# Kernel tuning notes

Measured on AMD Instinct MI355X. Metric: run time of the kernel, lower is better.

The kernel has to match this reference:

```python
"""Hybrid bidirectional encoder layer (parallel head groups, Hymba-style).

Per layer (sandwich RMSNorm around every sub-layer, Conformer macaron FFNs):
  x = x + 0.5 * post1(SwiGLU_1(pre1(x)))
  h = pre_mix(x); z = h @ w_in           (one combined input projection)
     z -> [pool channels | q | k | v]
     mixer A: multi-scale centred pooling (windows 2,4,8,16), minus token,
              per-group linear map, per-channel scale      -> (B,S,POOL_DIM)
     mixer B: dilated sliding-window attention, 3 head groups with
              (window, dilation) = (128,1),(512,4),(2048,16), ALiBi bias,
              group outputs weighted by their softmax denominators
                                                            -> (B,S,ATTN_DIM)
  x = x + post_mix(concat(A, B) @ w_out)
  x = x + 0.5 * post2(SwiGLU_2(pre2(x)))
Input x: (BATCH, SEQ, D_MODEL) float32; output: (BATCH, SEQ, D_MODEL).
All per-layer weights carry a leading DEPTH axis.
"""
import math
import jax, jax.numpy as jnp
from jax import lax
import numpy as np

D_MODEL = 1024
BATCH = 8
SEQ = 8192
DEPTH = 1

HEAD_DIM = 64
POOL_WINDOWS = (2, 4, 8, 16)
POOL_GROUP_DIM = D_MODEL // 16
POOL_DIM = len(POOL_WINDOWS) * POOL_GROUP_DIM
ATTN_GROUPS = ((128, 1), (512, 4), (2048, 16))
N_ATTN_HEADS = (D_MODEL - POOL_DIM) // HEAD_DIM
HEADS_PER_GROUP = N_ATTN_HEADS // len(ATTN_GROUPS)
ATTN_DIM = N_ATTN_HEADS * HEAD_DIM
D_MIX = POOL_DIM + ATTN_DIM
D_IN = POOL_DIM + 3 * ATTN_DIM
D_FF = 64 * int(math.ceil(8 * D_MODEL / (3 * 64)))
RMS_EPS = 1e-6


def alibi_slopes():
    s = np.array([2.0 ** (-8.0 * (i + 1) / N_ATTN_HEADS) for i in range(N_ATTN_HEADS)], np.float32)
    return jnp.asarray(s)


def rmsnorm(x, g):
    xf = x.astype(jnp.float32)
    y = xf * lax.rsqrt(jnp.mean(xf * xf, axis=-1, keepdims=True) + RMS_EPS)
    return (y * g.astype(jnp.float32)).astype(x.dtype)


def swiglu(h, w_gate, w_up, w_down):
    return (jax.nn.silu(h @ w_gate) * (h @ w_up)) @ w_down


def pool_mixer(u, w_lin, scale):
    """u: (B,S,POOL_DIM). Centred mean over [t - w/2, t + w/2) (boundary-clipped,
    divided by actual count) minus the token, per-group linear, per-channel scale."""
    B, S, _ = u.shape
    G = len(POOL_WINDOWS)
    uf = u.astype(jnp.float32).reshape(B, S, G, POOL_GROUP_DIM)
    csum = jnp.concatenate([jnp.zeros((B, 1, G, POOL_GROUP_DIM), jnp.float32),
                            jnp.cumsum(uf, axis=1)], axis=1)
    t = jnp.arange(S)
    outs = []
    for g, w in enumerate(POOL_WINDOWS):
        lo = jnp.clip(t - w // 2, 0, S)
        hi = jnp.clip(t - w // 2 + w, 0, S)
        cg = csum[:, :, g]
        win_sum = jnp.take(cg, hi, axis=1) - jnp.take(cg, lo, axis=1)
        mean = win_sum / (hi - lo).astype(jnp.float32)[None, :, None]
        outs.append(mean - uf[:, :, g])
    y = jnp.stack(outs, axis=2).astype(u.dtype)
    y = jnp.einsum('bsgc,gce->bsge', y, w_lin)
    return y.reshape(B, S, POOL_DIM) * scale


def dilated_window_attention(q, k, v, window, dilation, slopes):
    """q,k,v: (B,S,H,Dh). Each query t attends to t + j*dilation for
    |j| <= (window/2)/dilation (both sides, plus itself), keys gathered by stride
    via the residue-class reshape; banded blocks of size n_side. ALiBi bias
    -m_h * |t - s|. Returns normalised output (B,S,H,Dh) and log-denominator (B,S,H)."""
    B, S, H, Dh = q.shape
    n_side = (window // 2) // dilation
    blk = n_side
    L = S // dilation
    nb = -(-L // blk)
    Lp = nb * blk

    def to_sub(a):
        return a.reshape(B, L, dilation, H, Dh).transpose(0, 2, 1, 3, 4).reshape(B * dilation, L, H, Dh)

    def windows(a):
        a = jnp.pad(to_sub(a), ((0, 0), (blk, Lp - L + blk), (0, 0), (0, 0)))
        a = a.reshape(-1, nb + 2, blk, H, Dh)
        return jnp.concatenate([a[:, :-2], a[:, 1:-1], a[:, 2:]], axis=2)

    qs = jnp.pad(to_sub(q), ((0, 0), (0, Lp - L), (0, 0), (0, 0))).reshape(-1, nb, blk, H, Dh)
    kw, vw = windows(k), windows(v)

    rel = jnp.arange(3 * blk)[None, :] - blk - jnp.arange(blk)[:, None]
    key_idx = (jnp.arange(nb)[:, None] - 1) * blk + jnp.arange(3 * blk)[None, :]
    valid = (jnp.abs(rel) <= n_side)[None] & ((key_idx >= 0) & (key_idx < L))[:, None, :]
    dist = (jnp.abs(rel) * dilation).astype(jnp.float32)
    bias = -slopes.astype(jnp.float32)[:, None, None] * dist[None]

    s = jnp.einsum('znqhd,znkhd->znhqk', qs, kw).astype(jnp.float32) * (Dh ** -0.5)
    s = jnp.where(valid[None, :, None], s + bias[None, None], -jnp.inf)
    m = jnp.max(s, axis=-1, keepdims=True)
    p = jnp.exp(s - m)
    den = jnp.sum(p, axis=-1)
    o = jnp.einsum('znhqk,znkhd->znqhd', p, vw.astype(jnp.float32))
    den_t = jnp.swapaxes(den, 2, 3)
    o = o / den_t[..., None]
    lse = jnp.swapaxes(m[..., 0], 2, 3) + jnp.log(den_t)

    def from_sub(a):
        a = a.reshape((B, dilation, Lp) + a.shape[3:])[:, :, :L]
        a = jnp.swapaxes(a, 1, 2)
        return a.reshape((B, S) + a.shape[3:])

    return from_sub(o), from_sub(lse)


def attention_mixer(q, k, v):
    """q,k,v: (B,S,N_ATTN_HEADS,HEAD_DIM) -> (B,S,ATTN_DIM)."""
    B, S = q.shape[:2]
    slopes = alibi_slopes()
    outs, lses = [], []
    for gi, (window, dilation) in enumerate(ATTN_GROUPS):
        hs = slice(gi * HEADS_PER_GROUP, (gi + 1) * HEADS_PER_GROUP)
        o, lse = dilated_window_attention(q[:, :, hs], k[:, :, hs], v[:, :, hs],
                                          window, dilation, slopes[hs])
        outs.append(o)
        lses.append(lse)
    alpha = jax.nn.softmax(jnp.stack(lses, axis=0), axis=0)
    o = jnp.concatenate([outs[g] * alpha[g][..., None] for g in range(len(ATTN_GROUPS))], axis=2)
    return o.reshape(B, S, ATTN_DIM).astype(q.dtype)


def setup_inputs(seed: int = 0) -> dict:
    key = jax.random.key(seed)
    ks = jax.random.split(key, 20)
    f32 = jnp.float32

    def nrm(k, shape, fan_in):
        return jax.random.normal(k, shape, f32) * (fan_in ** -0.5)

    def gain(k, n):
        return 1.0 + 0.02 * jax.random.normal(k, (DEPTH, n), f32)

    return {
        "x": jax.random.normal(ks[0], (BATCH, SEQ, D_MODEL), f32),
        "g_ffn1_pre": gain(ks[1], D_MODEL),
        "w1_gate": nrm(ks[2], (DEPTH, D_MODEL, D_FF), D_MODEL),
        "w1_up": nrm(ks[3], (DEPTH, D_MODEL, D_FF), D_MODEL),
        "w1_down": nrm(ks[4], (DEPTH, D_FF, D_MODEL), D_FF),
        "g_ffn1_post": gain(ks[5], D_MODEL),
        "g_mix_pre": gain(ks[6], D_MODEL),
        "w_in": nrm(ks[7], (DEPTH, D_MODEL, D_IN), D_MODEL),
        "w_pool_lin": nrm(ks[8], (DEPTH, len(POOL_WINDOWS), POOL_GROUP_DIM, POOL_GROUP_DIM), POOL_GROUP_DIM),
        "pool_scale": gain(ks[9], POOL_DIM),
        "w_out": nrm(ks[10], (DEPTH, D_MIX, D_MODEL), D_MIX),
        "g_mix_post": gain(ks[11], D_MODEL),
        "g_ffn2_pre": gain(ks[12], D_MODEL),
        "w2_gate": nrm(ks[13], (DEPTH, D_MODEL, D_FF), D_MODEL),
        "w2_up": nrm(ks[14], (DEPTH, D_MODEL, D_FF), D_MODEL),
        "w2_down": nrm(ks[15], (DEPTH, D_FF, D_MODEL), D_FF),
        "g_ffn2_post": gain(ks[16], D_MODEL),
    }


def reference(x, g_ffn1_pre, w1_gate, w1_up, w1_down, g_ffn1_post, g_mix_pre, w_in,
              w_pool_lin, pool_scale, w_out, g_mix_post, g_ffn2_pre, w2_gate, w2_up,
              w2_down, g_ffn2_post):
    B, S, _ = x.shape
    for l in range(DEPTH):
        x = x + 0.5 * rmsnorm(swiglu(rmsnorm(x, g_ffn1_pre[l]), w1_gate[l], w1_up[l], w1_down[l]),
                              g_ffn1_post[l])
        h = rmsnorm(x, g_mix_pre[l])
        z = h @ w_in[l]
        u = z[..., :POOL_DIM]
        qkv = z[..., POOL_DIM:].reshape(B, S, 3, N_ATTN_HEADS, HEAD_DIM)
        a_pool = pool_mixer(u, w_pool_lin[l], pool_scale[l])
        a_attn = attention_mixer(qkv[:, :, 0], qkv[:, :, 1], qkv[:, :, 2])
        mix = jnp.concatenate([a_pool.astype(x.dtype), a_attn.astype(x.dtype)], axis=-1) @ w_out[l]
        x = x + rmsnorm(mix, g_mix_post[l])
        x = x + 0.5 * rmsnorm(swiglu(rmsnorm(x, g_ffn2_pre[l]), w2_gate[l], w2_up[l], w2_down[l]),
                              g_ffn2_post[l])
    return x
```

## Files before the change

kernel.hip:

```cpp
#include <hip/hip_runtime.h>
#include <hip/hip_cooperative_groups.h>
#include <cstdio>
#include <cstdint>
namespace cg = cooperative_groups;

#define LAS __attribute__((address_space(3)))
typedef unsigned short bf16_t;
typedef short bf16x8 __attribute__((ext_vector_type(8)));
typedef short s16x4 __attribute__((ext_vector_type(4)));
typedef float f32x4 __attribute__((ext_vector_type(4)));
typedef float f32x2 __attribute__((ext_vector_type(2)));
typedef unsigned u32x4 __attribute__((ext_vector_type(4)));
typedef unsigned u32x2 __attribute__((ext_vector_type(2)));
typedef __bf16 bf16v2 __attribute__((ext_vector_type(2)));

constexpr int BATCH = 8, SEQ = 8192, DM = 1024, MROWS = BATCH * SEQ;
constexpr int DFF = 2752, DFFP = 2816;
constexpr int NGU = 2 * DFFP;
constexpr int DIN = 2560, NHEAD = 12;
constexpr int QOFF = 256, KOFF_Z = 1024, VOFF_Z = 1792;
constexpr float RMS_EPS = 1e-6f;

constexpr size_t MiB = 1u << 20;
constexpr size_t WS_WGU1 = 0, WS_WD1 = 12 * MiB, WS_WIN = 18 * MiB, WS_WOUT = 24 * MiB, WS_WGU2 = 26 * MiB, WS_WD2 = 38 * MiB, WS_WLT = 44 * MiB;
constexpr size_t WS_LSE = 45 * MiB;
constexpr size_t WS_H = 64 * MiB;
constexpr size_t WS_Y = 192 * MiB;
constexpr size_t WS_A = 320 * MiB;
constexpr size_t WS_END = 672 * MiB;
static_assert((size_t)NGU * DM * 2 <= 12 * MiB && (size_t)DM * DFFP * 2 <= 6 * MiB && (size_t)DIN * DM * 2 <= 6 * MiB, "weight map");

__device__ __forceinline__ unsigned pk_bf16(float lo, float hi) { f32x2 v = {lo, hi}; bf16v2 c = __builtin_convertvector(v, bf16v2); return __builtin_bit_cast(unsigned, c); }
__device__ __forceinline__ float bf_lo(unsigned u) { return __uint_as_float(u << 16); }
__device__ __forceinline__ float bf_hi(unsigned u) { return __uint_as_float(u & 0xffff0000u); }
__device__ __forceinline__ float wave_sum(float v) {
#pragma unroll
    for (int o = 1; o < 64; o <<= 1) v += __shfl_xor(v, o);
    return v;
}

namespace pg8 {
constexpr int BM = 256, BK = 64, HALF = 128, HTB = HALF * BK * 2, STAGE_BYTES = 8 * HTB, NXCD = 8, WGM = 8;
__host__ __device__ __forceinline__ int lds_byte(int r, int c) { const int st = (r >> 4) * 2 + (c >> 5), rr = r & 15, cc = c & 31, ob = rr * 64 + cc * 2; return st * 1024 + (ob ^ (((ob >> 9) & 1) << 5)); }
__host__ __device__ __forceinline__ void stage_rc(int b, int& R, int& C) { const int st = b / 1024, sb = b % 1024, swz = sb ^ (((sb >> 9) & 1) << 5); R = (st >> 1) * 16 + swz / 64; C = (st & 1) * 32 + (swz % 64) / 2; }
__host__ __device__ __forceinline__ int perm32(int rho) { const int n = rho >> 4, i = rho & 15; return 8 * (i >> 2) + 4 * n + (i & 3); }

struct Unit { int pm, pn; };
struct Gemm { const bf16_t* A; const bf16_t* Bt; int M, N, K; };

struct StaticOrder {
    int nM, nN, nwg, G, c;
    __host__ __device__ void init(int M, int N, int G_, int c_) { nM = M / BM; nN = N / BM; nwg = nM * nN; G = G_; c = c_; }
    __host__ __device__ bool next(int i, Unit& u) const {
        const long L = (long)i * G + c; if (L >= nwg) return false;
        int wgid = (int)L; { const int q = nwg / NXCD, r = nwg % NXCD, xcd = wgid % NXCD, off = wgid / NXCD; wgid = (xcd < r ? xcd * (q + 1) : r * (q + 1) + (xcd - r) * q) + off; }
        const int nig = WGM * nN, gid = wgid / nig, fm = gid * WGM, gsz = (nM - fm) < WGM ? (nM - fm) : WGM;
        u.pm = fm + ((wgid % nig) % gsz); u.pn = (wgid % nig) / gsz; return true;
    }
    __device__ __forceinline__ void a_ready(const Unit&) const {}
    __device__ __forceinline__ void done(const Unit&) const {}
};

constexpr int EPI_PITCH = 144, EPI_WAVE_BYTES = 16 * EPI_PITCH;
struct EpiBf16 {
    static constexpr bool PERM = true, AFTER_DRAIN = false;
    bf16_t* O; int ldc;
    __device__ __forceinline__ void operator()(const f32x4 (&acc)[2][2][4][2], const Unit& u, int wr, int wc, int fr, int fq, LAS unsigned char* stg) const {
        const int lane = fr + 16 * fq, r4 = lane >> 2, c4 = lane & 3;
        bf16_t* base = O + (size_t)(u.pm * BM + wr * 64 + r4) * ldc + u.pn * BM + wc * 32 + c4 * 8;
        LAS unsigned char* wp = stg + fr * EPI_PITCH + fq * 16; const LAS unsigned char* rp = stg + r4 * EPI_PITCH + c4 * 16;
#pragma unroll
        for (int ai = 0; ai < 2; ++ai)
#pragma unroll
            for (int m = 0; m < 4; ++m) {
#pragma unroll
                for (int bj = 0; bj < 2; ++bj) { const f32x4 v0 = acc[ai][bj][m][0], v1 = acc[ai][bj][m][1];
                    u32x4 w; w.x = pk_bf16(v0[0], v0[1]); w.y = pk_bf16(v0[2], v0[3]); w.z = pk_bf16(v1[0], v1[1]); w.w = pk_bf16(v1[2], v1[3]);
                    *(LAS u32x4*)(wp + bj * 64) = w; }
                bf16_t* rowp = base + (size_t)(ai * HALF + m * 16) * ldc;
#pragma unroll
                for (int bj = 0; bj < 2; ++bj) { const u32x4 v = *(const LAS u32x4*)(rp + bj * 64); *(u32x4*)(rowp + bj * HALF) = v; }
            }
    }
};
__device__ __forceinline__ float silu_mul(float g, float u) { const float e = __builtin_amdgcn_exp2f(g * -1.44269504089f); return g * __builtin_amdgcn_rcpf(1.0f + e) * u; }
struct EpiSwiGLU {
    static constexpr bool PERM = true, AFTER_DRAIN = false;
    bf16_t* O; int ldc;
    __device__ __forceinline__ void operator()(const f32x4 (&acc)[2][2][4][2], const Unit& u, int wr, int wc, int fr, int fq, LAS unsigned char* stg) const {
        const int lane = fr + 16 * fq, r4 = lane >> 2, c4 = lane & 3;
        bf16_t* base = O + (size_t)(u.pm * BM + wr * 64 + r4) * ldc + u.pn * HALF + wc * 32 + c4 * 8;
        LAS unsigned char* wp = stg + fr * EPI_PITCH + fq * 16; const LAS unsigned char* rp = stg + r4 * EPI_PITCH + c4 * 16;
#pragma unroll
        for (int ai = 0; ai < 2; ++ai)
#pragma unroll
            for (int mp = 0; mp < 2; ++mp) {
#pragma unroll
                for (int mm = 0; mm < 2; ++mm) { const int m = 2 * mp + mm;
                    const f32x4 g0 = acc[ai][0][m][0], g1 = acc[ai][0][m][1], u0 = acc[ai][1][m][0], u1 = acc[ai][1][m][1];
                    u32x4 w; w.x = pk_bf16(silu_mul(g0[0], u0[0]), silu_mul(g0[1], u0[1])); w.y = pk_bf16(silu_mul(g0[2], u0[2]), silu_mul(g0[3], u0[3]));
                    w.z = pk_bf16(silu_mul(g1[0], u1[0]), silu_mul(g1[1], u1[1])); w.w = pk_bf16(silu_mul(g1[2], u1[2]), silu_mul(g1[3], u1[3]));
                    *(LAS u32x4*)(wp + mm * 64) = w; }
#pragma unroll
                for (int mm = 0; mm < 2; ++mm) { const u32x4 v = *(const LAS u32x4*)(rp + mm * 64); *(u32x4*)(base + (size_t)(ai * HALF + (2 * mp + mm) * 16) * ldc) = v; }
            }
    }
};

template <class Epi, class Sched, bool ALIGN_EPI = false, bool SP2 = false>
__device__ __forceinline__ void gemm_phase(LAS unsigned char* lds, const Gemm g, const Sched& S, const Epi& E) {
    const int tid = threadIdx.x, wid = __builtin_amdgcn_readfirstlane(tid >> 6), lane = tid & 63, wr = wid >> 2, wc = wid & 3, fr = lane & 15, fq = lane >> 4;
    const int K = g.K, nt = K / BK;
    unsigned voffA[2], voffB[2];
#pragma unroll
    for (int i = 0; i < 2; ++i) { int R, C; stage_rc(tid * 16 + i * 8192, R, C); const int Rb = Epi::PERM ? ((R & ~31) + perm32(R & 31)) : R;
        voffA[i] = (unsigned)(R * K + C) * 2u; voffB[i] = (unsigned)(Rb * K + C) * 2u; }
    const size_t kstep = (size_t)(BK * 2);
    const size_t hstep = (size_t)HALF * K * 2;
    const size_t tstep = 2 * hstep;
    const unsigned ldsw = (unsigned)wid * 1024u;
    const int aoff = lds_byte(wr * 64 + fr, fq * 8), boff = lds_byte(wc * 32 + fr, fq * 8);
#define PG8_SA(b, h) (((b) * 2 + (h)) * HTB)
#define PG8_SB(b, h) ((4 + (b) * 2 + (h)) * HTB)
#define PG8_STAGE(bufoff, gbase, voff) do { _Pragma("unroll") for (int _i = 0; _i < 2; ++_i) \
        __builtin_amdgcn_global_load_lds((const unsigned*)((const char*)(gbase) + (voff)[_i]), (LAS unsigned*)(lds + (bufoff) + ldsw + _i * 8192), 16, 0, 0); } while (0)
#define PG8_LDA(dst, b, h) do { _Pragma("unroll") for (int m = 0; m < 4; ++m) _Pragma("unroll") for (int k = 0; k < 2; ++k) dst[m][k] = *(const LAS bf16x8*)(lds + PG8_SA(b, h) + aoff + m * 2048 + k * 1024); } while (0)
#define PG8_LDB(dst, b, h) do { _Pragma("unroll") for (int n = 0; n < 2; ++n) _Pragma("unroll") for (int k = 0; k < 2; ++k) dst[n][k] = *(const LAS bf16x8*)(lds + PG8_SB(b, h) + boff + n * 2048 + k * 1024); } while (0)
#define PG8_MMA(ai, bj, At, Bt) do { __builtin_amdgcn_s_setprio(1); _Pragma("unroll") for (int m = 0; m < 4; ++m) _Pragma("unroll") for (int n = 0; n < 2; ++n) _Pragma("unroll") for (int k = 0; k < 2; ++k) \
        acc[ai][bj][m][n] = __builtin_amdgcn_mfma_f32_16x16x32_bf16(Bt[n][k], At[m][k], acc[ai][bj][m][n], 0, 0, 0); __builtin_amdgcn_s_setprio(0); } while (0)
#define PG8_WAIT_V(n) asm volatile("s_waitcnt vmcnt(" #n ")" ::: "memory")
#define PG8_WAIT_L(n) asm volatile("s_waitcnt lgkmcnt(" #n ")" ::: "memory")
#define PG8_BAR __builtin_amdgcn_s_barrier()
#define PG8_SCHED __builtin_amdgcn_sched_barrier(0)
    Unit cur, nxt; int ui = 0;
    if (!S.next(0, cur)) return;
    f32x4 acc[2][2][4][2];
#pragma unroll
    for (int a = 0; a < 2; ++a)
#pragma unroll
        for (int b = 0; b < 2; ++b)
#pragma unroll
            for (int m = 0; m < 4; ++m)
#pragma unroll
                for (int n = 0; n < 2; ++n) acc[a][b][m][n] = (f32x4){0.f, 0.f, 0.f, 0.f};
    bf16x8 At[4][2], B0[2][2], B1[2][2];
    const char* cA = (const char*)g.A + (size_t)cur.pm * tstep; const char* cB = (const char*)g.Bt + (size_t)cur.pn * tstep;
    S.a_ready(cur);
    if constexpr (SP2) {
        PG8_STAGE(PG8_SB(0, 0), cB, voffB); PG8_STAGE(PG8_SB(0, 1), cB + hstep, voffB); PG8_STAGE(PG8_SA(0, 0), cA, voffA); PG8_STAGE(PG8_SA(0, 1), cA + hstep, voffA);
        if (wr == 1) PG8_BAR;
        PG8_WAIT_V(2); PG8_BAR;
        PG8_STAGE(PG8_SB(1, 0), cB + kstep, voffB); PG8_STAGE(PG8_SA(1, 0), cA + kstep, voffA); PG8_STAGE(PG8_SB(1, 1), cB + hstep + kstep, voffB);
        PG8_WAIT_V(6); PG8_BAR;
    } else {
// ... 20 lines not shown
            PG8_LDB(B0, 1, 0); PG8_LDB(B1, 1, 1); PG8_SCHED; PG8_LDA(At, 1, 0); PG8_STAGE(PG8_SA(0, 1), a2 + hstep, voffA);
            PG8_WAIT_V(8); PG8_WAIT_L(0); PG8_BAR; PG8_MMA(0, 0, At, B0); PG8_MMA(0, 1, At, B1); PG8_BAR; PG8_SCHED;
            PG8_LDA(At, 1, 1); PG8_STAGE(PG8_SB(1, 0), b3, voffB); PG8_STAGE(PG8_SB(1, 1), b3 + hstep, voffB); PG8_STAGE(PG8_SA(1, 0), a3, voffA);
            PG8_WAIT_V(8); PG8_WAIT_L(0); PG8_BAR; PG8_MMA(1, 0, At, B0); PG8_MMA(1, 1, At, B1); PG8_BAR; PG8_SCHED;
            } else {
            PG8_LDB(B0, 0, 0); PG8_SCHED; PG8_LDA(At, 0, 0); PG8_STAGE(PG8_SA(1, 1), a1 + hstep, voffA);
            PG8_WAIT_L(8); PG8_BAR; PG8_WAIT_L(0); PG8_MMA(0, 0, At, B0); PG8_BAR; PG8_SCHED;
            PG8_LDB(B1, 0, 1); PG8_STAGE(PG8_SB(0, 0), b2, voffB);
            PG8_BAR; PG8_WAIT_L(0); PG8_MMA(0, 1, At, B1); PG8_BAR;
            PG8_LDA(At, 0, 1); PG8_STAGE(PG8_SA(0, 0), a2, voffA);
            PG8_BAR; PG8_WAIT_L(0); PG8_MMA(1, 0, At, B0); PG8_BAR; PG8_SCHED;
            PG8_STAGE(PG8_SB(0, 1), b2 + hstep, voffB);
            PG8_WAIT_V(6); PG8_BAR; PG8_MMA(1, 1, At, B1); PG8_BAR;
            PG8_LDB(B0, 1, 0); PG8_SCHED; PG8_LDA(At, 1, 0); PG8_STAGE(PG8_SA(0, 1), a2 + hstep, voffA);
            PG8_WAIT_L(8); PG8_BAR; PG8_WAIT_L(0); PG8_MMA(0, 0, At, B0); PG8_BAR; PG8_SCHED;
            PG8_LDB(B1, 1, 1); PG8_STAGE(PG8_SB(1, 0), b3, voffB);
            PG8_BAR; PG8_WAIT_L(0); PG8_MMA(0, 1, At, B1); PG8_BAR;
            PG8_LDA(At, 1, 1); PG8_STAGE(PG8_SA(1, 0), a3, voffA);
            PG8_BAR; PG8_WAIT_L(0); PG8_MMA(1, 0, At, B0); PG8_BAR; PG8_SCHED;
            PG8_STAGE(PG8_SB(1, 1), b3 + hstep, voffB);
            PG8_WAIT_V(6); PG8_BAR; PG8_MMA(1, 1, At, B1); PG8_BAR;
            }
        }
        if constexpr (ALIGN_EPI) { if (wr == 0) PG8_BAR; }
        if constexpr (!Epi::AFTER_DRAIN) { E(acc, cur, wr, wc, fr, fq, lds + STAGE_BYTES + wid * EPI_WAVE_BYTES); S.done(cur); }
        if (!has_next) break;
#pragma unroll
        for (int a = 0; a < 2; ++a)
#pragma unroll
            for (int b = 0; b < 2; ++b)
#pragma unroll
                for (int m = 0; m < 4; ++m)
#pragma unroll
                    for (int n = 0; n < 2; ++n) acc[a][b][m][n] = (f32x4){0.f, 0.f, 0.f, 0.f};
        cur = nxt; cA = nA; cB = nB; ++ui;
        if constexpr (ALIGN_EPI) { if (wr == 1) PG8_BAR; }
    }
    PG8_WAIT_V(0);
    if constexpr (!ALIGN_EPI) { if (wr == 0) PG8_BAR; }
    PG8_BAR;
#undef PG8_SA
#undef PG8_SB
#undef PG8_STAGE
#undef PG8_LDA
#undef PG8_LDB
#undef PG8_MMA
#undef PG8_WAIT_V
#undef PG8_WAIT_L
#undef PG8_BAR
#undef PG8_SCHED
}
}

constexpr int NWAVES = 8, NTHREADS = NWAVES * 64;
constexpr int RING_BYTES = 131072, LDS_BYTES = RING_BYTES + 8 * pg8::EPI_WAVE_BYTES;

__device__ __forceinline__ void transpose_item(const float* W, int N, bf16_t* WT, int ldt, int k0, int n0, int drow0, LAS float* scr, int lane) {
#pragma unroll 8
    for (int i = 0; i < 32; ++i) { const int kk = 2 * i + (lane >> 5); scr[kk * 33 + (lane & 31)] = W[(size_t)(k0 + kk) * N + n0 + (lane & 31)]; }
    asm volatile("s_waitcnt lgkmcnt(0)" ::: "memory");
    const int c = lane & 7;
#pragma unroll
    for (int j = 0; j < 4; ++j) { const int n = (lane >> 3) + 8 * j; const LAS float* s = scr + (8 * c) * 33 + n;
        u32x4 o; o.x = pk_bf16(s[0 * 33], s[1 * 33]); o.y = pk_bf16(s[2 * 33], s[3 * 33]); o.z = pk_bf16(s[4 * 33], s[5 * 33]); o.w = pk_bf16(s[6 * 33], s[7 * 33]);
        *(u32x4*)(WT + (size_t)(drow0 + n) * ldt + k0 + 8 * c) = o; }
    asm volatile("s_waitcnt lgkmcnt(0)" ::: "memory");
}

struct Args { const float* in[17]; float* out; unsigned char* ws; int ph_lo, ph_hi; };

__device__ __forceinline__ void p0_weights(const Args& a, LAS unsigned char* lds, int gw, int NGW, int wave, int lane, int gtid, int NGT) {
    LAS float* scr = (LAS float*)(lds + wave * 16384);
    unsigned char* ws = a.ws;
    constexpr int I_G = (DM / 64) * (DFF / 32);
    constexpr int I_D = (DFF / 64) * (DM / 32);
    constexpr int I_IN = (DM / 64) * (DIN / 32);
    constexpr int I_OUT = (DM / 64) * (DM / 32);
    constexpr int NITEMS = 2 * (2 * I_G + I_D) + I_IN + I_OUT;
    for (int it = gw; it < NITEMS; it += NGW) {
        int r = it;
        bool done = false;
#pragma unroll
        for (int f = 0; f < 2; ++f) {
            if (done) break;
            const float* Wg = a.in[f ? 13 : 2]; const float* Wu = a.in[f ? 14 : 3]; const float* Wd = a.in[f ? 15 : 4];
            bf16_t* WGU = (bf16_t*)(ws + (f ? WS_WGU2 : WS_WGU1)); bf16_t* WD = (bf16_t*)(ws + (f ? WS_WD2 : WS_WD1));
            if (r < 2 * I_G) { const int up = r >= I_G; const int q = up ? r - I_G : r; const int nblk = DFF / 32, kb = q / nblk, nb = q % nblk, n0 = nb * 32;
                transpose_item(up ? Wu : Wg, DFF, WGU, DM, kb * 64, n0, 256 * (n0 >> 7) + (n0 & 127) + (up ? 128 : 0), scr, lane); done = true; break; }
            r -= 2 * I_G;
            if (r < I_D) { const int nblk = DM / 32, kb = r / nblk, nb = r % nblk; transpose_item(Wd, DM, WD, DFFP, kb * 64, nb * 32, nb * 32, scr, lane); done = true; break; }
            r -= I_D;
        }
        if (done) continue;
        if (r < I_IN) { const int nblk = DIN / 32, kb = r / nblk, nb = r % nblk; transpose_item(a.in[7], DIN, (bf16_t*)(ws + WS_WIN), DM, kb * 64, nb * 32, nb * 32, scr, lane); continue; }
        r -= I_IN;
        { const int nblk = DM / 32, kb = r / nblk, nb = r % nblk; transpose_item(a.in[10], DM, (bf16_t*)(ws + WS_WOUT), DM, kb * 64, nb * 32, nb * 32, scr, lane); }
    }
    for (int f = 0; f < 2; ++f) {
        u32x4* WGU = (u32x4*)(ws + (f ? WS_WGU2 : WS_WGU1)); u32x4* WD = (u32x4*)(ws + (f ? WS_WD2 : WS_WD1));
        for (int i = gtid; i < 128 * 128; i += NGT) { const int pr = i >> 7, c = i & 127; const int row = 256 * 21 + (pr < 64 ? 64 + pr : 128 + pr); WGU[(size_t)row * (DM / 8) + c] = (u32x4){0u, 0u, 0u, 0u}; }
        for (int i = gtid; i < 1024 * 8; i += NGT) { const int row = i >> 3, c = i & 7; WD[(size_t)row * (DFFP / 8) + (DFF / 8) + c] = (u32x4){0u, 0u, 0u, 0u}; }
    }
    { bf16_t* wlt = (bf16_t*)(ws + WS_WLT); const float* wl = a.in[8];
      for (int i = gtid; i < 4 * 64 * 64; i += NGT) { const int g = i >> 12, e = (i >> 6) & 63, c = i & 63; wlt[i] = (bf16_t)(pk_bf16(wl[g * 4096 + c * 64 + e], 0.f) & 0xffffu); } }
}

template <bool HAS_Y, bool WRITE_X, bool WRITE_H>
__device__ __forceinline__ void norm_pass(const float* xin, const bf16_t* y, const float* gpost, float coef, float* xout, const float* gnext, bf16_t* hout, int gw, int NGW, int lane) {
    f32x4 gp[4], gn[4];
#pragma unroll
    for (int j = 0; j < 4; ++j) { gp[j] = HAS_Y ? *(const f32x4*)(gpost + 4 * lane + 256 * j) : (f32x4){0.f, 0.f, 0.f, 0.f}; gn[j] = WRITE_H ? *(const f32x4*)(gnext + 4 * lane + 256 * j) : (f32x4){0.f, 0.f, 0.f, 0.f}; }
    f32x4 nv[4]; u32x2 nyr[4];
    if (gw < MROWS) {
        const f32x4* xr = (const f32x4*)(xin + (size_t)gw * DM) + lane;
#pragma unroll
        for (int j = 0; j < 4; ++j) nv[j] = xr[64 * j];
        if constexpr (HAS_Y) { const u32x2* yr = (const u32x2*)(y + (size_t)gw * DM) + lane;
#pragma unroll
            for (int j = 0; j < 4; ++j) nyr[j] = yr[64 * j]; }
    }
    for (int row = gw; row < MROWS; row += NGW) {
        f32x4 v[4]; u32x2 yraw[4];
#pragma unroll
        for (int j = 0; j < 4; ++j) { v[j] = nv[j]; if constexpr (HAS_Y) yraw[j] = nyr[j]; }
        const int nrow = row + NGW;
        if (nrow < MROWS) {
            const f32x4* xr = (const f32x4*)(xin + (size_t)nrow * DM) + lane;
#pragma unroll
            for (int j = 0; j < 4; ++j) nv[j] = xr[64 * j];
            if constexpr (HAS_Y) { const u32x2* yr = (const u32x2*)(y + (size_t)nrow * DM) + lane;
#pragma unroll
                for (int j = 0; j < 4; ++j) nyr[j] = yr[64 * j]; }
        }
        if constexpr (HAS_Y) {
            f32x4 yv[4]; float ss = 0.f;
#pragma unroll
            for (int j = 0; j < 4; ++j) { const u32x2 u = yraw[j]; yv[j] = (f32x4){bf_lo(u.x), bf_hi(u.x), bf_lo(u.y), bf_hi(u.y)}; ss += (yv[j].x * yv[j].x + yv[j].y * yv[j].y) + (yv[j].z * yv[j].z + yv[j].w * yv[j].w); }
            const float r = coef * __builtin_amdgcn_rsqf(wave_sum(ss) * (1.0f / DM) + RMS_EPS);
#pragma unroll
            for (int j = 0; j < 4; ++j) v[j] = v[j] + yv[j] * gp[j] * r;
        }
        if constexpr (WRITE_X) {
            f32x4* xo = (f32x4*)(xout + (size_t)row * DM) + lane;
#pragma unroll
            for (int j = 0; j < 4; ++j) xo[64 * j] = v[j];
        }
        if constexpr (WRITE_H) {
            float ss = 0.f;
#pragma unroll
            for (int j = 0; j < 4; ++j) ss += (v[j].x * v[j].x + v[j].y * v[j].y) + (v[j].z * v[j].z + v[j].w * v[j].w);
            const float r = __builtin_amdgcn_rsqf(wave_sum(ss) * (1.0f / DM) + RMS_EPS);
            u32x2* ho = (u32x2*)(hout + (size_t)row * DM) + lane;
#pragma unroll
            for (int j = 0; j < 4; ++j) { const f32x4 h = v[j] * gn[j] * r; ho[64 * j] = (u32x2){pk_bf16(h.x, h.y), pk_bf16(h.z, h.w)}; }
        }
    }
}

template <int GI>
__device__ __forceinline__ void pool_task(const bf16_t* z, const bf16_t* wlt, const float* pscale, bf16_t* mix, int strip, int lane) {
    constexpr int HW = 1 << GI, WN = 2 * HW;
    const int fr = lane & 15, fq = lane >> 4;
    const int row = strip * 16 + fr, t = row & (SEQ - 1), bbase = row - t;
    const int lo = max(t - HW, 0), hi = min(t + HW, SEQ);
    const float inv = 1.0f / (float)(hi - lo);
    bf16x8 yb[2];
#pragma unroll
    for (int kk = 0; kk < 2; ++kk) {
        const int c0 = GI * 64 + 8 * fq + 32 * kk;
        u32x4 ld[WN];
#pragma unroll
        for (int i = 0; i < WN; ++i) { const int tt = min(max(t - HW + i, 0), SEQ - 1); ld[i] = *(const u32x4*)(z + (size_t)(bbase + tt) * DIN + c0); }
        float s[8];
#pragma unroll
        for (int e = 0; e < 8; ++e) s[e] = 0.f;
#pragma unroll
        for (int i = 0; i < WN; ++i) { const int tt = t - HW + i; const float mk = (tt >= 0 && tt < SEQ) ? 1.0f : 0.0f; const u32x4 u = ld[i];
            s[0] += mk * bf_lo(u.x); s[1] += mk * bf_hi(u.x); s[2] += mk * bf_lo(u.y); s[3] += mk * bf_hi(u.y); s[4] += mk * bf_lo(u.z); s[5] += mk * bf_hi(u.z); s[6] += mk * bf_lo(u.w); s[7] += mk * bf_hi(u.w); }
        const u32x4 u = ld[HW];
        u32x4 p; p.x = pk_bf16(s[0] * inv - bf_lo(u.x), s[1] * inv - bf_hi(u.x)); p.y = pk_bf16(s[2] * inv - bf_lo(u.y), s[3] * inv - bf_hi(u.y));
        p.z = pk_bf16(s[4] * inv - bf_lo(u.z), s[5] * inv - bf_hi(u.z)); p.w = pk_bf16(s[6] * inv - bf_lo(u.w), s[7] * inv - bf_hi(u.w));
        yb[kk] = __builtin_bit_cast(bf16x8, p);
    }
#pragma unroll
    for (int eb = 0; eb < 4; ++eb) {
        f32x4 acc = {0.f, 0.f, 0.f, 0.f};
#pragma unroll
        for (int kk = 0; kk < 2; ++kk) { const bf16x8 wa = *(const bf16x8*)(wlt + (size_t)GI * 4096 + (16 * eb + fr) * 64 + 8 * fq + 32 * kk);
            acc = __builtin_amdgcn_mfma_f32_16x16x32_bf16(wa, yb[kk], acc, 0, 0, 0); }
        const f32x4 sc = *(const f32x4*)(pscale + GI * 64 + 16 * eb + 4 * fq);
        acc = acc * sc;
        *(u32x2*)(mix + (size_t)row * DM + GI * 64 + 16 * eb + 4 * fq) = (u32x2){pk_bf16(acc.x, acc.y), pk_bf16(acc.z, acc.w)};
    }
}
__device__ __forceinline__ void pool_phase(const bf16_t* z, const bf16_t* wlt, const float* pscale, bf16_t* mix, int gw, int NGW, int lane) {
    for (int strip = gw; strip < MROWS / 16; strip += NGW) {
        pool_task<0>(z, wlt, pscale, mix, strip, lane); pool_task<1>(z, wlt, pscale, mix, strip, lane);
        pool_task<2>(z, wlt, pscale, mix, strip, lane); pool_task<3>(z, wlt, pscale, mix, strip, lane);
    }
}

constexpr int AT_PITCH = 144, AT_ROWS = 272, AT_KOFF = 0, AT_VOFF = AT_ROWS * AT_PITCH;
struct AtUnit { int h, dsh, L, n0; size_t rowbase; };
__device__ __forceinline__ AtUnit at_decode(int unit) {
    AtUnit u; const int bh = unit >> 6, j = unit & 63, b = bh / NHEAD; u.h = bh - b * NHEAD; const int g = u.h >> 2;
    u.dsh = 2 * g; u.L = SEQ >> u.dsh;
    const int r = j >> (6 - u.dsh), c = j & ((64 >> u.dsh) - 1); u.n0 = c * 128; u.rowbase = (size_t)b * SEQ + r; return u;
}
__device__ __forceinline__ void at_fetch(const bf16_t* z, const AtUnit& u, int tid, int w, int fr, int fq, u32x4 (&kv)[4], u32x4 (&vv)[4], bf16x8 (&qf)[2]) {
// ... 56 lines not shown
#pragma unroll
        for (int db = 0; db < 4; ++db) o[db] = (f32x4){0.f, 0.f, 0.f, 0.f};
        const int tq = (lane & 15) >> 2, tp = lane & 3;
#pragma unroll
        for (int cc = 0; cc < 5; ++cc) {
            u32x4 pp; pp.x = pk_bf16(s[2 * cc][0], s[2 * cc][1]); pp.y = pk_bf16(s[2 * cc][2], s[2 * cc][3]);
            if (cc < 4) { pp.z = pk_bf16(s[2 * cc + 1][0], s[2 * cc + 1][1]); pp.w = pk_bf16(s[2 * cc + 1][2], s[2 * cc + 1][3]); } else { pp.z = 0u; pp.w = 0u; }
            const bf16x8 pb = __builtin_bit_cast(bf16x8, pp);
            const LAS unsigned char* vp = lds + AT_VOFF + (16 * w + 32 * cc + 4 * fq + tq) * AT_PITCH + 8 * tp;
#pragma unroll
            for (int db = 0; db < 4; ++db) {
                const s16x4 v0 = __builtin_amdgcn_ds_read_tr16_b64_v4i16((LAS s16x4*)(vp + 32 * db));
                const s16x4 v1 = __builtin_amdgcn_ds_read_tr16_b64_v4i16((LAS s16x4*)(vp + 16 * AT_PITCH + 32 * db));
                const bf16x8 va = {v0[0], v0[1], v0[2], v0[3], v1[0], v1[1], v1[2], v1[3]};
                o[db] = __builtin_amdgcn_mfma_f32_16x16x32_bf16(va, pb, o[db], 0, 0, 0);
            }
        }
        const float inv = 1.0f / sum;
        bf16_t* op = mix + qrow * DM + 256 + h * 64 + 4 * fq;
#pragma unroll
        for (int db = 0; db < 4; ++db) { const f32x4 v = o[db] * inv; *(u32x2*)(op + 16 * db) = (u32x2){pk_bf16(v.x, v.y), pk_bf16(v.z, v.w)}; }
        if (fq == 0) lse[qrow * NHEAD + h] = (mx + __builtin_amdgcn_logf(sum)) * 0.69314718056f;
    }
    __syncthreads();
}

__device__ __forceinline__ void alpha_pass(bf16_t* mix, const float* lse, int gw, int NGW, int lane) {
    const int hg = lane >> 4;
    for (int row = gw; row < MROWS; row += NGW) {
        const float* lr = lse + (size_t)row * NHEAD;
        const float l0 = lr[hg], l1 = lr[4 + hg], l2 = lr[8 + hg];
        const float m = fmaxf(l0, fmaxf(l1, l2));
        const float e0 = __expf(l0 - m), e1 = __expf(l1 - m), e2 = __expf(l2 - m);
        const float inv = 1.0f / (e0 + e1 + e2);
        const float al[3] = {e0 * inv, e1 * inv, e2 * inv};
        u32x2* p = (u32x2*)(mix + (size_t)row * DM + 256) + lane;
#pragma unroll
        for (int i = 0; i < 3; ++i) { const u32x2 u = p[64 * i]; const float a = al[i];
            p[64 * i] = (u32x2){pk_bf16(bf_lo(u.x) * a, bf_hi(u.x) * a), pk_bf16(bf_lo(u.y) * a, bf_hi(u.y) * a)}; }
    }
}

__global__ void __launch_bounds__(NTHREADS, 2) fwd_kernel(Args args) {
    extern __shared__ __attribute__((aligned(16))) unsigned char lds_raw[];
    LAS unsigned char* lds = (LAS unsigned char*)lds_raw;
    cg::grid_group grid = cg::this_grid();
    const int tid = threadIdx.x, lane = tid & 63, wave = __builtin_amdgcn_readfirstlane(tid >> 6);
    const int G = gridDim.x, bid = blockIdx.x;
    const int gw = bid * NWAVES + wave, NGW = G * NWAVES, gtid = bid * NTHREADS + tid, NGT = G * NTHREADS;
    unsigned char* ws = args.ws;
    bf16_t* WGU1 = (bf16_t*)(ws + WS_WGU1); bf16_t* WD1 = (bf16_t*)(ws + WS_WD1); bf16_t* WIN = (bf16_t*)(ws + WS_WIN); bf16_t* WOUT = (bf16_t*)(ws + WS_WOUT);
    bf16_t* WGU2 = (bf16_t*)(ws + WS_WGU2); bf16_t* WD2 = (bf16_t*)(ws + WS_WD2); bf16_t* WLT = (bf16_t*)(ws + WS_WLT);
    float* LSE = (float*)(ws + WS_LSE);
    bf16_t* HB = (bf16_t*)(ws + WS_H); bf16_t* YB = (bf16_t*)(ws + WS_Y); bf16_t* AB = (bf16_t*)(ws + WS_A); bf16_t* ZB = AB;
    const float* x = args.in[0]; float* out = args.out;
    const int lo = args.ph_lo, hi = args.ph_hi;
#define IN(k) (lo <= (k) && (k) < hi)
#define SEAM(k) do { if (IN(k) && IN((k) + 1)) grid.sync(); } while (0)

    if (IN(0)) { p0_weights(args, lds, gw, NGW, wave, lane, gtid, NGT);
        norm_pass<false, false, true>(x, nullptr, nullptr, 0.f, nullptr, args.in[1], HB, gw, NGW, lane); }
    SEAM(0);
    if (IN(1)) { pg8::Gemm g{HB, WGU1, MROWS, NGU, DM}; pg8::StaticOrder S; S.init(MROWS, NGU, G, bid); pg8::EpiSwiGLU E{AB, DFFP};
        pg8::gemm_phase<pg8::EpiSwiGLU, pg8::StaticOrder, true, true>(lds, g, S, E); }
    SEAM(1);
    if (IN(2)) { pg8::Gemm g{AB, WD1, MROWS, DM, DFFP}; pg8::StaticOrder S; S.init(MROWS, DM, G, bid); pg8::EpiBf16 E{YB, DM};
        pg8::gemm_phase<pg8::EpiBf16, pg8::StaticOrder, true, true>(lds, g, S, E); }
    SEAM(2);
    if (IN(3)) norm_pass<true, true, true>(x, YB, args.in[5], 0.5f, out, args.in[6], HB, gw, NGW, lane);
    SEAM(3);
    if (IN(4)) { pg8::Gemm g{HB, WIN, MROWS, DIN, DM}; pg8::StaticOrder S; S.init(MROWS, DIN, G, bid); pg8::EpiBf16 E{ZB, DIN};
        pg8::gemm_phase<pg8::EpiBf16, pg8::StaticOrder, true, true>(lds, g, S, E); }
    SEAM(4);
    if (IN(5)) { pool_phase(ZB, WLT, args.in[9], HB, gw, NGW, lane); attn_phase(lds, ZB, HB, LSE, G, bid, tid); }
    SEAM(5);
    if (IN(6)) alpha_pass(HB, LSE, gw, NGW, lane);
    SEAM(6);
    if (IN(7)) { pg8::Gemm g{HB, WOUT, MROWS, DM, DM}; pg8::StaticOrder S; S.init(MROWS, DM, G, bid); pg8::EpiBf16 E{YB, DM};
        pg8::gemm_phase<pg8::EpiBf16, pg8::StaticOrder, true, true>(lds, g, S, E); }
    SEAM(7);
    if (IN(8)) norm_pass<true, true, true>(out, YB, args.in[11], 1.0f, out, args.in[12], HB, gw, NGW, lane);
    SEAM(8);
    if (IN(9)) { pg8::Gemm g{HB, WGU2, MROWS, NGU, DM}; pg8::StaticOrder S; S.init(MROWS, NGU, G, bid); pg8::EpiSwiGLU E{AB, DFFP};
        pg8::gemm_phase<pg8::EpiSwiGLU, pg8::StaticOrder, true, true>(lds, g, S, E); }
    SEAM(9);
    if (IN(10)) { pg8::Gemm g{AB, WD2, MROWS, DM, DFFP}; pg8::StaticOrder S; S.init(MROWS, DM, G, bid); pg8::EpiBf16 E{YB, DM};
        pg8::gemm_phase<pg8::EpiBf16, pg8::StaticOrder, true, true>(lds, g, S, E); }
    SEAM(10);
    if (IN(11)) norm_pass<true, true, false>(out, YB, args.in[16], 0.5f, out, nullptr, nullptr, gw, NGW, lane);
#undef IN
#undef SEAM
}

constexpr int NPHASES = 12;
#ifndef MK_PER_PHASE
#define MK_PER_PHASE 0
#endif

extern "C" void kernel_launch(void* const* d_in, const int* in_sizes, int n_in, void* d_out, int out_size, void* d_ws, size_t ws_size, hipStream_t stream) {
    static int grid = 0;
    if (grid == 0) {
        if (n_in != 17 || out_size != MROWS * DM || ws_size < WS_END) { fprintf(stderr, "kernel_launch: unexpected shapes (n_in %d out %d ws %zu)\n", n_in, out_size, ws_size); grid = -1; return; }
        int dev = 0, cus = 0, per_cu = 0;
        hipGetDevice(&dev);
        hipDeviceGetAttribute(&cus, hipDeviceAttributeMultiprocessorCount, dev);
        if (hipFuncSetAttribute((const void*)fwd_kernel, hipFuncAttributeMaxDynamicSharedMemorySize, LDS_BYTES) != hipSuccess) { fprintf(stderr, "kernel_launch: hipFuncSetAttribute failed\n"); grid = -1; return; }
        if (hipOccupancyMaxActiveBlocksPerMultiprocessor(&per_cu, (const void*)fwd_kernel, NTHREADS, LDS_BYTES) != hipSuccess || per_cu < 1) { fprintf(stderr, "kernel_launch: occupancy query gave %d\n", per_cu); per_cu = 1; }
        (void)hipGetLastError();
        grid = cus * per_cu;
        fprintf(stderr, "kernel_launch: cus %d per_cu %d grid %d\n", cus, per_cu, grid);
    }
    if (grid < 0) return;
    Args a{};
    for (int i = 0; i < 17; ++i) a.in[i] = (const float*)d_in[i];
    a.out = (float*)d_out; a.ws = (unsigned char*)d_ws;
#if MK_PER_PHASE
    for (int p = 0; p < NPHASES; ++p) { a.ph_lo = p; a.ph_hi = p + 1; hipLaunchKernelGGL(fwd_kernel, dim3(grid), dim3(NTHREADS), LDS_BYTES, stream, a); }
#else
    a.ph_lo = 0; a.ph_hi = NPHASES;
    void* kargs[] = {&a};
    hipError_t e = hipLaunchCooperativeKernel((const void*)fwd_kernel, dim3(grid), dim3(NTHREADS), kargs, LDS_BYTES, stream);
    if (e != hipSuccess) fprintf(stderr, "kernel_launch: cooperative launch failed: %s (grid %d)\n", hipGetErrorString(e), grid);
#endif
}
```

Baseline: 3.172 ms.

## Add hierarchical XCD grid barrier, bf16 residual stream, packed SiLU, batched transpose loads

```diff
diff --git a/kernel.hip b/kernel.hip
--- a/kernel.hip
+++ b/kernel.hip
@@ -23,11 +23,13 @@
 
 constexpr size_t MiB = 1u << 20;
 constexpr size_t WS_WGU1 = 0, WS_WD1 = 12 * MiB, WS_WIN = 18 * MiB, WS_WOUT = 24 * MiB, WS_WGU2 = 26 * MiB, WS_WD2 = 38 * MiB, WS_WLT = 44 * MiB;
+constexpr size_t WS_CTL = 48 * MiB, CTL_BYTES = 16384;
 constexpr size_t WS_LSE = 45 * MiB;
 constexpr size_t WS_H = 64 * MiB;
 constexpr size_t WS_Y = 192 * MiB;
 constexpr size_t WS_A = 320 * MiB;
-constexpr size_t WS_END = 672 * MiB;
+constexpr size_t WS_XB = 672 * MiB;
+constexpr size_t WS_END = 800 * MiB;
 static_assert((size_t)NGU * DM * 2 <= 12 * MiB && (size_t)DM * DFFP * 2 <= 6 * MiB && (size_t)DIN * DM * 2 <= 6 * MiB, "weight map");
 
 __device__ __forceinline__ unsigned pk_bf16(float lo, float hi) { f32x2 v = {lo, hi}; bf16v2 c = __builtin_convertvector(v, bf16v2); return __builtin_bit_cast(unsigned, c); }
@@ -83,7 +85,11 @@
             }
     }
 };
-__device__ __forceinline__ float silu_mul(float g, float u) { const float e = __builtin_amdgcn_exp2f(g * -1.44269504089f); return g * __builtin_amdgcn_rcpf(1.0f + e) * u; }
+__device__ __forceinline__ unsigned silu_mul_pk(float g0, float g1, float u0, float u1) {
+    const f32x2 g = {g0, g1}, u = {u0, u1}; const f32x2 t = g * -1.44269504089f;
+    f32x2 e; e.x = __builtin_amdgcn_exp2f(t.x); e.y = __builtin_amdgcn_exp2f(t.y);
+    const f32x2 d = e + 1.0f; f32x2 r; r.x = __builtin_amdgcn_rcpf(d.x); r.y = __builtin_amdgcn_rcpf(d.y);
+    const f32x2 o = (g * u) * r; return pk_bf16(o.x, o.y); }
 struct EpiSwiGLU {
     static constexpr bool PERM = true, AFTER_DRAIN = false;
     bf16_t* O; int ldc;
@@ -98,8 +104,8 @@
 #pragma unroll
                 for (int mm = 0; mm < 2; ++mm) { const int m = 2 * mp + mm;
                     const f32x4 g0 = acc[ai][0][m][0], g1 = acc[ai][0][m][1], u0 = acc[ai][1][m][0], u1 = acc[ai][1][m][1];
-                    u32x4 w; w.x = pk_bf16(silu_mul(g0[0], u0[0]), silu_mul(g0[1], u0[1])); w.y = pk_bf16(silu_mul(g0[2], u0[2]), silu_mul(g0[3], u0[3]));
-                    w.z = pk_bf16(silu_mul(g1[0], u1[0]), silu_mul(g1[1], u1[1])); w.w = pk_bf16(silu_mul(g1[2], u1[2]), silu_mul(g1[3], u1[3]));
+                    u32x4 w; w.x = silu_mul_pk(g0[0], g0[1], u0[0], u0[1]); w.y = silu_mul_pk(g0[2], g0[3], u0[2], u0[3]);
+                    w.z = silu_mul_pk(g1[0], g1[1], u1[0], u1[1]); w.w = silu_mul_pk(g1[2], g1[3], u1[2], u1[3]);
                     *(LAS u32x4*)(wp + mm * 64) = w; }
 #pragma unroll
                 for (int mm = 0; mm < 2; ++mm) { const u32x4 v = *(const LAS u32x4*)(rp + mm * 64); *(u32x4*)(base + (size_t)(ai * HALF + (2 * mp + mm) * 16) * ldc) = v; }
@@ -226,12 +232,83 @@
 }
 }
 
+#define XB_TMO      128
+#define XB_XCNT(j)  (256  + 64 * (j))
+#define XB_XSUB(j)  (1280 + 64 * (j))
+#define XB_XGEN(j)  (2304 + 64 * (j))
+#define XB_TOP      3328
+#define XB_TOPGEN   3392
+#define XCD_BAR_WORDS 3456
+#define XB_SPIN_CAP (1u << 18)
+
+__device__ __forceinline__ unsigned xb_ld(unsigned* p)              { return __hip_atomic_load(p, __ATOMIC_RELAXED, __HIP_MEMORY_SCOPE_AGENT); }
+__device__ __forceinline__ unsigned xb_add(unsigned* p, unsigned v) { return __hip_atomic_fetch_add(p, v, __ATOMIC_RELAXED, __HIP_MEMORY_SCOPE_AGENT); }
+__device__ __forceinline__ unsigned xb_xcc_id() { return (unsigned)__builtin_amdgcn_s_getreg((3 << 11) | 20) & 0xFu; }
+#define XB_SPIN(cond, bar) do { unsigned _sp = 0; while (cond) { __builtin_amdgcn_s_sleep(1); \
+    if ((++_sp & 255u) == 0u) { if (xb_ld(&(bar)[XB_TMO])) break; if (_sp > XB_SPIN_CAP) { atomicAdd(&(bar)[XB_TMO], 1u); break; } } } } while (0)
+
+struct XcdBarrier {
+    unsigned* bar; unsigned x;
+    volatile LAS unsigned* st;
+};
+
+__device__ __forceinline__ XcdBarrier xcd_barrier_post(unsigned* bar, volatile LAS unsigned* st) {
+    XcdBarrier b; b.bar = bar; b.x = xb_xcc_id(); b.st = st;
+    if (threadIdx.x == 0) (void)xb_add(&bar[XB_XCNT(b.x)], 1u);
+    return b;
+}
+__device__ __forceinline__ void xcd_barrier_complete(unsigned* bar, unsigned x, unsigned& nloc, unsigned& nx) {
+    const unsigned G = gridDim.x * gridDim.y * gridDim.z;
+    unsigned sum, cnt, mine, sp = 0u;
+    for (;;) {
+        sum = 0u; cnt = 0u; mine = 0u;
+#pragma unroll
+        for (unsigned j = 0; j < 16; ++j) { const unsigned c = xb_ld(&bar[XB_XCNT(j)]); sum += c; cnt += (c > 0u) ? 1u : 0u; mine = (j == x) ? c : mine; }
+        if (sum == G) break;
+        __builtin_amdgcn_s_sleep(1);
+        if ((++sp & 255u) == 0u) { if (xb_ld(&bar[XB_TMO])) break; if (sp > XB_SPIN_CAP) { atomicAdd(&bar[XB_TMO], 1u); break; } }
+    }
+    nloc = mine > 0u ? mine : 1u; nx = cnt > 0u ? cnt : 1u;
+}
+
+__device__ __forceinline__ void xcd_barrier(const XcdBarrier& b) {
+    asm volatile("s_waitcnt vmcnt(0)" ::: "memory");
+    __syncthreads();
+    if (threadIdx.x == 0) {
+        unsigned* bar = b.bar;
+        __builtin_amdgcn_s_waitcnt(0);
+        unsigned nloc = b.st[0], nx = b.st[1];
+        if (nloc == 0u) { xcd_barrier_complete(bar, b.x, nloc, nx); b.st[0] = nloc; b.st[1] = nx; }
+        const unsigned old = xb_add(&bar[XB_XSUB(b.x)], 1u);
+        const unsigned gen = old / nloc;
+        if (old + 1u == (gen + 1u) * nloc) {
+            __builtin_amdgcn_fence(__ATOMIC_RELEASE, "agent");
+            asm volatile("s_waitcnt vmcnt(0)" ::: "memory");
+            const unsigned og = xb_add(&bar[XB_TOP], 1u);
+            const unsigned tg = og / nx;
+            if (og + 1u == (tg + 1u) * nx) xb_add(&bar[XB_TOPGEN], 1u);
+            else XB_SPIN(xb_ld(&bar[XB_TOPGEN]) == tg, bar);
+            __builtin_amdgcn_fence(__ATOMIC_ACQUIRE, "agent");
+            xb_add(&bar[XB_XGEN(b.x)], 1u);
+            asm volatile("s_waitcnt vmcnt(0)" ::: "memory");
+        } else {
+            XB_SPIN(xb_ld(&bar[XB_XGEN(b.x)]) == gen, bar);
+            __builtin_amdgcn_fence(__ATOMIC_ACQUIRE, "agent");
+            asm volatile("s_waitcnt vmcnt(0)" ::: "memory");
+        }
+    }
+    __syncthreads();
+}
+
 constexpr int NWAVES = 8, NTHREADS = NWAVES * 64;
-constexpr int RING_BYTES = 131072, LDS_BYTES = RING_BYTES + 8 * pg8::EPI_WAVE_BYTES;
+constexpr int RING_BYTES = 131072, BARST_OFF = RING_BYTES + 8 * pg8::EPI_WAVE_BYTES, LDS_BYTES = BARST_OFF + 64;
 
 __device__ __forceinline__ void transpose_item(const float* W, int N, bf16_t* WT, int ldt, int k0, int n0, int drow0, LAS float* scr, int lane) {
-#pragma unroll 8
-    for (int i = 0; i < 32; ++i) { const int kk = 2 * i + (lane >> 5); scr[kk * 33 + (lane & 31)] = W[(size_t)(k0 + kk) * N + n0 + (lane & 31)]; }
+    float wv[32];
+#pragma unroll
+    for (int i = 0; i < 32; ++i) { const int kk = 2 * i + (lane >> 5); wv[i] = W[(size_t)(k0 + kk) * N + n0 + (lane & 31)]; }
+#pragma unroll
+    for (int i = 0; i < 32; ++i) { const int kk = 2 * i + (lane >> 5); scr[kk * 33 + (lane & 31)] = wv[i]; }
     asm volatile("s_waitcnt lgkmcnt(0)" ::: "memory");
     const int c = lane & 7;
 #pragma unroll
@@ -279,33 +356,25 @@
       for (int i = gtid; i < 4 * 64 * 64; i += NGT) { const int g = i >> 12, e = (i >> 6) & 63, c = i & 63; wlt[i] = (bf16_t)(pk_bf16(wl[g * 4096 + c * 64 + e], 0.f) & 0xffffu); } }
 }
 
-template <bool HAS_Y, bool WRITE_X, bool WRITE_H>
-__device__ __forceinline__ void norm_pass(const float* xin, const bf16_t* y, const float* gpost, float coef, float* xout, const float* gnext, bf16_t* hout, int gw, int NGW, int lane) {
+template <bool XIN_BF, bool HAS_Y, int XOUT, bool WRITE_H>
+__device__ __forceinline__ void norm_pass(const void* xin_, const bf16_t* y, const float* gpost, float coef, void* xout_, const float* gnext, bf16_t* hout, int gw, int NGW, int lane) {
     f32x4 gp[4], gn[4];
 #pragma unroll
     for (int j = 0; j < 4; ++j) { gp[j] = HAS_Y ? *(const f32x4*)(gpost + 4 * lane + 256 * j) : (f32x4){0.f, 0.f, 0.f, 0.f}; gn[j] = WRITE_H ? *(const f32x4*)(gnext + 4 * lane + 256 * j) : (f32x4){0.f, 0.f, 0.f, 0.f}; }
-    f32x4 nv[4]; u32x2 nyr[4];
-    if (gw < MROWS) {
-        const f32x4* xr = (const f32x4*)(xin + (size_t)gw * DM) + lane;
-#pragma unroll
-        for (int j = 0; j < 4; ++j) nv[j] = xr[64 * j];
-        if constexpr (HAS_Y) { const u32x2* yr = (const u32x2*)(y + (size_t)gw * DM) + lane;
-#pragma unroll
-            for (int j = 0; j < 4; ++j) nyr[j] = yr[64 * j]; }
-    }
+    f32x4 nv[4]; u32x2 nxr[4]; u32x2 nyr[4];
+#define NP_LOAD(r_) do { \
+        if constexpr (XIN_BF) { const u32x2* xr = (const u32x2*)((const bf16_t*)xin_ + (size_t)(r_) * DM) + lane; _Pragma("unroll") for (int j = 0; j < 4; ++j) nxr[j] = xr[64 * j]; } \
+        else { const f32x4* xr = (const f32x4*)((const float*)xin_ + (size_t)(r_) * DM) + lane; _Pragma("unroll") for (int j = 0; j < 4; ++j) nv[j] = xr[64 * j]; } \
+        if constexpr (HAS_Y) { const u32x2* yr = (const u32x2*)(y + (size_t)(r_) * DM) + lane; _Pragma("unroll") for (int j = 0; j < 4; ++j) nyr[j] = yr[64 * j]; } } while (0)
+    if (gw < MROWS) NP_LOAD(gw);
     for (int row = gw; row < MROWS; row += NGW) {
         f32x4 v[4]; u32x2 yraw[4];
 #pragma unroll
-        for (int j = 0; j < 4; ++j) { v[j] = nv[j]; if constexpr (HAS_Y) yraw[j] = nyr[j]; }
+        for (int j = 0; j < 4; ++j) {
+            if constexpr (XIN_BF) v[j] = (f32x4){bf_lo(nxr[j].x), bf_hi(nxr[j].x), bf_lo(nxr[j].y), bf_hi(nxr[j].y)}; else v[j] = nv[j];
+            if constexpr (HAS_Y) yraw[j] = nyr[j]; }
         const int nrow = row + NGW;
-        if (nrow < MROWS) {
-            const f32x4* xr = (const f32x4*)(xin + (size_t)nrow * DM) + lane;
-#pragma unroll
-            for (int j = 0; j < 4; ++j) nv[j] = xr[64 * j];
-            if constexpr (HAS_Y) { const u32x2* yr = (const u32x2*)(y + (size_t)nrow * DM) + lane;
-#pragma unroll
-                for (int j = 0; j < 4; ++j) nyr[j] = yr[64 * j]; }
-        }
+        if (nrow < MROWS) NP_LOAD(nrow);
         if constexpr (HAS_Y) {
             f32x4 yv[4]; float ss = 0.f;
 #pragma unroll
@@ -314,10 +383,15 @@
 #pragma unroll
             for (int j = 0; j < 4; ++j) v[j] = v[j] + yv[j] * gp[j] * r;
         }
-        if constexpr (WRITE_X) {
-            f32x4* xo = (f32x4*)(xout + (size_t)row * DM) + lane;
+        if constexpr (XOUT == 1) {
+            f32x4* xo = (f32x4*)((float*)xout_ + (size_t)row * DM) + lane;
 #pragma unroll
             for (int j = 0; j < 4; ++j) xo[64 * j] = v[j];
+        }
+        if constexpr (XOUT == 2) {
+            u32x2* xo = (u32x2*)((bf16_t*)xout_ + (size_t)row * DM) + lane;
+#pragma unroll
+            for (int j = 0; j < 4; ++j) xo[64 * j] = (u32x2){pk_bf16(v[j].x, v[j].y), pk_bf16(v[j].z, v[j].w)};
         }
         if constexpr (WRITE_H) {
             float ss = 0.f;
@@ -329,6 +403,7 @@
             for (int j = 0; j < 4; ++j) { const f32x4 h = v[j] * gn[j] * r; ho[64 * j] = (u32x2){pk_bf16(h.x, h.y), pk_bf16(h.z, h.w)}; }
         }
     }
+#undef NP_LOAD
 }
 
 template <int GI>
@@ -491,14 +566,18 @@
     bf16_t* WGU1 = (bf16_t*)(ws + WS_WGU1); bf16_t* WD1 = (bf16_t*)(ws + WS_WD1); bf16_t* WIN = (bf16_t*)(ws + WS_WIN); bf16_t* WOUT = (bf16_t*)(ws + WS_WOUT);
     bf16_t* WGU2 = (bf16_t*)(ws + WS_WGU2); bf16_t* WD2 = (bf16_t*)(ws + WS_WD2); bf16_t* WLT = (bf16_t*)(ws + WS_WLT);
     float* LSE = (float*)(ws + WS_LSE);
-    bf16_t* HB = (bf16_t*)(ws + WS_H); bf16_t* YB = (bf16_t*)(ws + WS_Y); bf16_t* AB = (bf16_t*)(ws + WS_A); bf16_t* ZB = AB;
+    bf16_t* HB = (bf16_t*)(ws + WS_H); bf16_t* YB = (bf16_t*)(ws + WS_Y); bf16_t* AB = (bf16_t*)(ws + WS_A); bf16_t* ZB = AB; bf16_t* XB = (bf16_t*)(ws + WS_XB);
     const float* x = args.in[0]; float* out = args.out;
     const int lo = args.ph_lo, hi = args.ph_hi;
+    if (tid < 16) ((LAS unsigned*)(lds + BARST_OFF))[tid] = 0u;
+    __syncthreads();
+    XcdBarrier bar = xcd_barrier_post((unsigned*)(ws + WS_CTL), (volatile LAS unsigned*)(lds + BARST_OFF));
+    if (lo < 0) grid.sync();
 #define IN(k) (lo <= (k) && (k) < hi)
-#define SEAM(k) do { if (IN(k) && IN((k) + 1)) grid.sync(); } while (0)
+#define SEAM(k) do { if (IN(k) && IN((k) + 1)) xcd_barrier(bar); } while (0)
 
     if (IN(0)) { p0_weights(args, lds, gw, NGW, wave, lane, gtid, NGT);
-        norm_pass<false, false, true>(x, nullptr, nullptr, 0.f, nullptr, args.in[1], HB, gw, NGW, lane); }
+        norm_pass<false, false, 0, true>(x, nullptr, nullptr, 0.f, nullptr, args.in[1], HB, gw, NGW, lane); }
     SEAM(0);
     if (IN(1)) { pg8::Gemm g{HB, WGU1, MROWS, NGU, DM}; pg8::StaticOrder S; S.init(MROWS, NGU, G, bid); pg8::EpiSwiGLU E{AB, DFFP};
         pg8::gemm_phase<pg8::EpiSwiGLU, pg8::StaticOrder, true, true>(lds, g, S, E); }
@@ -506,7 +585,7 @@
     if (IN(2)) { pg8::Gemm g{AB, WD1, MROWS, DM, DFFP}; pg8::StaticOrder S; S.init(MROWS, DM, G, bid); pg8::EpiBf16 E{YB, DM};
         pg8::gemm_phase<pg8::EpiBf16, pg8::StaticOrder, true, true>(lds, g, S, E); }
     SEAM(2);
-    if (IN(3)) norm_pass<true, true, true>(x, YB, args.in[5], 0.5f, out, args.in[6], HB, gw, NGW, lane);
+    if (IN(3)) norm_pass<false, true, 2, true>(x, YB, args.in[5], 0.5f, XB, args.in[6], HB, gw, NGW, lane);
     SEAM(3);
     if (IN(4)) { pg8::Gemm g{HB, WIN, MROWS, DIN, DM}; pg8::StaticOrder S; S.init(MROWS, DIN, G, bid); pg8::EpiBf16 E{ZB, DIN};
         pg8::gemm_phase<pg8::EpiBf16, pg8::StaticOrder, true, true>(lds, g, S, E); }
@@ -518,7 +597,7 @@
     if (IN(7)) { pg8::Gemm g{HB, WOUT, MROWS, DM, DM}; pg8::StaticOrder S; S.init(MROWS, DM, G, bid); pg8::EpiBf16 E{YB, DM};
         pg8::gemm_phase<pg8::EpiBf16, pg8::StaticOrder, true, true>(lds, g, S, E); }
     SEAM(7);
-    if (IN(8)) norm_pass<true, true, true>(out, YB, args.in[11], 1.0f, out, args.in[12], HB, gw, NGW, lane);
+    if (IN(8)) norm_pass<true, true, 2, true>(XB, YB, args.in[11], 1.0f, XB, args.in[12], HB, gw, NGW, lane);
     SEAM(8);
     if (IN(9)) { pg8::Gemm g{HB, WGU2, MROWS, NGU, DM}; pg8::StaticOrder S; S.init(MROWS, NGU, G, bid); pg8::EpiSwiGLU E{AB, DFFP};
         pg8::gemm_phase<pg8::EpiSwiGLU, pg8::StaticOrder, true, true>(lds, g, S, E); }
@@ -526,7 +605,7 @@
     if (IN(10)) { pg8::Gemm g{AB, WD2, MROWS, DM, DFFP}; pg8::StaticOrder S; S.init(MROWS, DM, G, bid); pg8::EpiBf16 E{YB, DM};
         pg8::gemm_phase<pg8::EpiBf16, pg8::StaticOrder, true, true>(lds, g, S, E); }
     SEAM(10);
-    if (IN(11)) norm_pass<true, true, false>(out, YB, args.in[16], 0.5f, out, nullptr, nullptr, gw, NGW, lane);
+    if (IN(11)) norm_pass<true, true, 1, false>(XB, YB, args.in[16], 0.5f, out, nullptr, nullptr, gw, NGW, lane);
 #undef IN
 #undef SEAM
 }
@@ -557,6 +636,7 @@
     for (int p = 0; p < NPHASES; ++p) { a.ph_lo = p; a.ph_hi = p + 1; hipLaunchKernelGGL(fwd_kernel, dim3(grid), dim3(NTHREADS), LDS_BYTES, stream, a); }
 #else
     a.ph_lo = 0; a.ph_hi = NPHASES;
+    if (hipMemsetAsync((char*)d_ws + WS_CTL, 0, CTL_BYTES, stream) != hipSuccess) { fprintf(stderr, "kernel_launch: memset failed\n"); return; }
     void* kargs[] = {&a};
     hipError_t e = hipLaunchCooperativeKernel((const void*)fwd_kernel, dim3(grid), dim3(NTHREADS), kargs, LDS_BYTES, stream);
     if (e != hipSuccess) fprintf(stderr, "kernel_launch: cooperative launch failed: %s (grid %d)\n", hipGetErrorString(e), grid);
```

Result: faster. 2.842 ms (-10.4%).
